# Kernel optimization log

Measured on AMD Instinct MI355X. Metric: run time of the kernel, lower is better.

Reference implementation:

```python
"""One layer of a hybrid diffusion / flow-matching backbone over latent tokens.

Inputs:
  x      (BATCH, SEQ, D_MODEL)      noisy latent tokens (flattened GRID_W-wide latent grid, raster order)
  c      (BATCH, D_MODEL)           per-sample conditioning (timestep + pooled condition)
  ctx    (BATCH, CTX_LEN, D_MODEL)  context tokens, an un-noised prefix sharing the trunk weights
  c_ctx  (D_MODEL,)                 learned constant conditioning vector for the context tokens
  plus per-layer parameters (leading DEPTH axis).
Output:
  (BATCH, SEQ, D_MODEL) latent stream after DEPTH layers.

Each layer: adaLN-modulated sandwich-RMSNorm sub-layers.
  token mixing: one combined input projection, columns split into two parallel head groups
    group A (D_MODEL/2 channels): Conformer convolution module (GLU -> depthwise conv width 31 -> LayerNorm -> swish)
    group B (D_MODEL/2 channels, 8 heads): bidirectional HGRN2 gated linear recurrence with state expansion,
      chunkwise; latent scans start from the final context scan state of the same direction
    concatenation over groups -> one output projection
  channel mixing: squared-ReLU MLP (hidden 4*D_MODEL).
"""
import jax
import jax.numpy as jnp
from jax import lax

D_MODEL = 2048
BATCH = 2
SEQ = 4096
DEPTH = 1

CTX_LEN = 256
D_CONV = D_MODEL // 2
D_REC = D_MODEL // 2
REC_DK = 128
REC_HEADS = D_REC // REC_DK
REC_DV = D_REC // REC_HEADS
REC_CHUNK = 64
CONV_K = 31
D_FF = 4 * D_MODEL
D_IN = 2 * D_CONV + 5 * D_REC
NORM_EPS = 1e-6


def rms_norm(x, w):
    xf = x.astype(jnp.float32)
    y = xf * lax.rsqrt(jnp.mean(xf * xf, axis=-1, keepdims=True) + NORM_EPS)
    return (y * w.astype(jnp.float32)).astype(x.dtype)


def layer_norm(x, w, b):
    xf = x.astype(jnp.float32)
    mu = jnp.mean(xf, axis=-1, keepdims=True)
    var = jnp.mean(jnp.square(xf - mu), axis=-1, keepdims=True)
    y = (xf - mu) * lax.rsqrt(var + NORM_EPS)
    return (y * w.astype(jnp.float32) + b.astype(jnp.float32)).astype(x.dtype)


def modulate(h, shift, scale):
    return h * (1 + scale) + shift


def heads(t):
    return t.reshape(t.shape[:-1] + (REC_HEADS, -1))


def flip(t):
    return jnp.flip(t, axis=1)


def depthwise_conv(u, w, b):
    pad = CONV_K // 2
    y = lax.conv_general_dilated(
        u, w[:, None, :].astype(u.dtype), window_strides=(1,), padding=[(pad, pad)],
        dimension_numbers=("NWC", "WIO", "NWC"), feature_group_count=u.shape[-1])
    return y + b.astype(u.dtype)


def conformer_branch(zc, conv_w, conv_b, ln_w, ln_b):
    a, gt = jnp.split(zc, 2, axis=-1)
    u = a * jax.nn.sigmoid(gt)
    u = depthwise_conv(u, conv_w, conv_b)
    return jax.nn.silu(layer_norm(u, ln_w, ln_b))


def rec_gate(fx, lb):
    f = lb + (1 - lb) * jax.nn.sigmoid(fx.astype(jnp.float32))
    return heads(1 - f), heads(jnp.log(f))


def gla_chunked(q, k, v, logf, s0):
    """S_t = diag(f_t) S_{t-1} + k_t v_t^T, o_t = S_t^T q_t in chunkwise form.
    q, k, logf: (B, L, H, DK) (q may be None); v: (B, L, H, DV); s0: (B, H, DK, DV).
    Returns (o (B, L, H, DV) float32 or None, final state (B, H, DK, DV))."""
    bsz, seq, nh, _ = k.shape
    n = seq // REC_CHUNK

    def blocks(t):
        return t.astype(jnp.float32).reshape(bsz, n, REC_CHUNK, nh, t.shape[-1]).transpose(1, 0, 3, 2, 4)

    kc, vc, gc = blocks(k), blocks(v), blocks(logf)
    b = jnp.cumsum(gc, axis=3)
    b_last = b[:, :, :, -1:, :]
    kv = jnp.einsum("nbhcd,nbhce->nbhde", kc * jnp.exp(b_last - b), vc)
    decay = jnp.exp(b_last[:, :, :, 0, :])

    def step(s, inp):
        dcy, kv_n = inp
        return dcy[..., None] * s + kv_n, s

    s_final, s_in = lax.scan(step, s0.astype(jnp.float32), (decay, kv))
    if q is None:
        return None, s_final
    qc = blocks(q)
    ref = REC_CHUNK // 2 - 1
    b_ref = b[:, :, :, ref:ref + 1, :]
    scores = jnp.einsum("nbhtd,nbhsd->nbhts", qc * jnp.exp(b - b_ref), kc * jnp.exp(b_ref - b))
    mask = jnp.tril(jnp.ones((REC_CHUNK, REC_CHUNK), dtype=bool))
    scores = jnp.where(mask, scores, 0.0)
    o = (jnp.einsum("nbhts,nbhse->nbhte", scores, vc)
         + jnp.einsum("nbhtd,nbhde->nbhte", qc * jnp.exp(b), s_in))
    o = o.transpose(1, 0, 3, 2, 4).reshape(bsz, seq, nh, v.shape[-1])
    return o, s_final


def bidir_hgrn2(q, i, ff, fb, lb, s0_f, s0_b):
    k_f, g_f = rec_gate(ff, lb[0])
    k_b, g_b = rec_gate(fb, lb[1])
    v = heads(i)
    qh = None if q is None else heads(jax.nn.silu(q))
    o_f, s_f = gla_chunked(qh, k_f, v, g_f, s0_f)
    o_b, s_b = gla_chunked(None if qh is None else flip(qh), flip(k_b), flip(v), flip(g_b), s0_b)
    if q is None:
        return None, s_f, s_b
    return o_f + flip(o_b), s_f, s_b


def mixer(h, w_in, w_out, conv_w, conv_b, ln_w, ln_b, lb, rec_norm_w, s0_f, s0_b):
    z = h @ w_in
    zc = z[..., :2 * D_CONV]
    q, g, i, ff, fb = jnp.split(z[..., 2 * D_CONV:], 5, axis=-1)
    u = conformer_branch(zc, conv_w, conv_b, ln_w, ln_b)
    o, s_f, s_b = bidir_hgrn2(q, i, ff, fb, lb, s0_f, s0_b)
    o = rms_norm(o, rec_norm_w.reshape(REC_HEADS, REC_DV)).astype(h.dtype)
    o = o.reshape(h.shape[:-1] + (D_REC,)) * jax.nn.silu(g)
    y = jnp.concatenate([u, o], axis=-1) @ w_out
    return y, s_f, s_b


def context_rec_states(h_ctx, w_in, lb, s0):
    z = h_ctx @ w_in[:, 2 * D_CONV + 2 * D_REC:]
    i, ff, fb = jnp.split(z, 3, axis=-1)
    _, s_f, s_b = bidir_hgrn2(None, i, ff, fb, lb, s0, s0)
    return s_f, s_b


def sq_relu_mlp(h, w_up, w_down):
    return jnp.square(jax.nn.relu(h @ w_up)) @ w_down


def setup_inputs(seed: int = 0) -> dict:
    key = jax.random.key(seed)
    ks = jax.random.split(key, 20)
    D = D_MODEL

    def nrm(k, shape, s):
        return jax.random.normal(k, shape, jnp.float32) * s

    return {
        "x": nrm(ks[0], (BATCH, SEQ, D), 1.0),
        "c": nrm(ks[1], (BATCH, D), 1.0),
        "ctx": nrm(ks[2], (BATCH, CTX_LEN, D), 1.0),
        "c_ctx": nrm(ks[3], (D,), 1.0),
        "w_ada": nrm(ks[4], (DEPTH, D, 6 * D), D ** -0.5),
        "b_ada": nrm(ks[5], (DEPTH, 6 * D), 0.02),
        "mix_pre_w": 1.0 + nrm(ks[6], (DEPTH, D), 0.02),
        "mix_post_w": 1.0 + nrm(ks[7], (DEPTH, D), 0.02),
        "mlp_pre_w": 1.0 + nrm(ks[8], (DEPTH, D), 0.02),
        "mlp_post_w": 1.0 + nrm(ks[9], (DEPTH, D), 0.02),
        "w_in": nrm(ks[10], (DEPTH, D, D_IN), D ** -0.5),
        "conv_w": nrm(ks[11], (DEPTH, CONV_K, D_CONV), CONV_K ** -0.5),
        "conv_b": nrm(ks[12], (DEPTH, D_CONV), 0.02),
        "conv_ln_w": 1.0 + nrm(ks[13], (DEPTH, D_CONV), 0.02),
        "conv_ln_b": nrm(ks[14], (DEPTH, D_CONV), 0.02),
        "rec_lb_logits": nrm(ks[15], (DEPTH + 1, 2, D_REC), 0.1),
        "rec_norm_w": 1.0 + nrm(ks[16], (DEPTH, D_REC), 0.02),
        "w_out": nrm(ks[17], (DEPTH, D_CONV + D_REC, D), (D_CONV + D_REC) ** -0.5),
        "w_up": nrm(ks[18], (DEPTH, D, D_FF), D ** -0.5),
        "w_down": nrm(ks[19], (DEPTH, D_FF, D), D_FF ** -0.5),
    }


def reference(x, c, ctx, c_ctx, w_ada, b_ada, mix_pre_w, mix_post_w, mlp_pre_w, mlp_post_w,
              w_in, conv_w, conv_b, conv_ln_w, conv_ln_b, rec_lb_logits, rec_norm_w,
              w_out, w_up, w_down):
    bsz = x.shape[0]
    lb_all = jnp.cumsum(jax.nn.softmax(rec_lb_logits.astype(jnp.float32), axis=0), axis=0)
    s_zero = jnp.zeros((bsz, REC_HEADS, REC_DK, REC_DV), jnp.float32)
    for l in range(DEPTH):
        mod_x = (jax.nn.silu(c) @ w_ada[l] + b_ada[l])[:, None, :]
        mod_c = jax.nn.silu(c_ctx) @ w_ada[l] + b_ada[l]
        sh1x, sc1x, g1x, sh2x, sc2x, g2x = jnp.split(mod_x, 6, axis=-1)
        sh1c, sc1c, g1c, sh2c, sc2c, g2c = jnp.split(mod_c, 6, axis=-1)
        lb = lb_all[l]

        hc = modulate(rms_norm(ctx, mix_pre_w[l]), sh1c, sc1c)
        if l < DEPTH - 1:
            yc, s_f, s_b = mixer(hc, w_in[l], w_out[l], conv_w[l], conv_b[l], conv_ln_w[l], conv_ln_b[l],
                                 lb, rec_norm_w[l], s_zero, s_zero)
            ctx = ctx + g1c * rms_norm(yc, mix_post_w[l])
            hc2 = modulate(rms_norm(ctx, mlp_pre_w[l]), sh2c, sc2c)
            ctx = ctx + g2c * rms_norm(sq_relu_mlp(hc2, w_up[l], w_down[l]), mlp_post_w[l])
        else:
            s_f, s_b = context_rec_states(hc, w_in[l], lb, s_zero)

        hx = modulate(rms_norm(x, mix_pre_w[l]), sh1x, sc1x)
        yx, _, _ = mixer(hx, w_in[l], w_out[l], conv_w[l], conv_b[l], conv_ln_w[l], conv_ln_b[l],
                         lb, rec_norm_w[l], s_f, s_b)
        x = x + g1x * rms_norm(yx, mix_post_w[l])
        hx2 = modulate(rms_norm(x, mlp_pre_w[l]), sh2x, sc2x)
        x = x + g2x * rms_norm(sq_relu_mlp(hx2, w_up[l], w_down[l]), mlp_post_w[l])
    return x
```

## Files before the change

kernel.hip:

```cpp
#include <hip/hip_runtime.h>
#include <hip/hip_cooperative_groups.h>
#include <cstdio>
#include <cstdint>
namespace cg = cooperative_groups;
namespace pg8 {
#define PG8_LAS __attribute__((address_space(3)))
typedef unsigned short bf16_t;
typedef short bf16x8 __attribute__((ext_vector_type(8)));
typedef float f32x4 __attribute__((ext_vector_type(4)));
typedef unsigned u32x4 __attribute__((ext_vector_type(4)));
constexpr int BM = 256, BK = 64, HALF = 128, HTB = HALF * BK * 2  , STAGE_BYTES = 8 * HTB, NXCD = 8, WGM = 8;

__host__ __device__ __forceinline__ int lds_byte(int r, int c) { const int st = (r >> 4) * 2 + (c >> 5), rr = r & 15, cc = c & 31, ob = rr * 64 + cc * 2; return st * 1024 + (ob ^ (((ob >> 9) & 1) << 5)); }
__host__ __device__ __forceinline__ void stage_rc(int b, int& R, int& C) { const int st = b / 1024, sb = b % 1024, swz = sb ^ (((sb >> 9) & 1) << 5); R = (st >> 1) * 16 + swz / 64; C = (st & 1) * 32 + (swz % 64) / 2; }
__host__ __device__ __forceinline__ int perm32(int rho) { const int n = rho >> 4, i = rho & 15; return 8 * (i >> 2) + 4 * n + (i & 3); }

struct Unit { int pm, pn; };
struct Gemm { const bf16_t* A; const bf16_t* Bt; int M, N, K; };

struct StaticOrder {
    int nM, nN, nwg, G, c;
    __host__ __device__ void init(int M, int N, int G_, int c_) { nM = M / BM; nN = N / BM; nwg = nM * nN; G = G_; c = c_; }
    __host__ __device__ bool next(int i, Unit& u) const {
        const long L = (long)i * G + c; if (L >= nwg) return false;
        int wgid = (int)L; { const int q = nwg / NXCD, r = nwg % NXCD, xcd = wgid % NXCD, off = wgid / NXCD; wgid = (xcd < r ? xcd * (q + 1) : r * (q + 1) + (xcd - r) * q) + off; }
        const int nig = WGM * nN, gid = wgid / nig, fm = gid * WGM, gsz = (nM - fm) < WGM ? (nM - fm) : WGM;
        u.pm = fm + ((wgid % nig) % gsz); u.pn = (wgid % nig) / gsz; return true;
    }
    __device__ __forceinline__ void a_ready(const Unit&) const {}
    __device__ __forceinline__ void done(const Unit&) const {}
};

__device__ __forceinline__ unsigned cvt_pk_bf16(float lo, float hi) { unsigned r; asm volatile("v_cvt_pk_bf16_f32 %0, %1, %2" : "=v"(r) : "v"(lo), "v"(hi)); return r; }
typedef float f32x2 __attribute__((ext_vector_type(2)));
template <int ACT  > struct EpiBf {
    static constexpr bool PERM = true, AFTER_DRAIN = false;
    bf16_t* O; int ldc;
    __device__ __forceinline__ void operator()(const f32x4 (&acc)[2][2][4][2], const Unit& u, int wr, int wc, int fr, int fq) const {
        const int row0 = u.pm * BM + wr * 64 + fr, col0 = u.pn * BM + wc * 32 + 8 * fq;
#pragma unroll
        for (int ai = 0; ai < 2; ++ai)
#pragma unroll
            for (int m = 0; m < 4; ++m) { bf16_t* rowp = O + (size_t)(row0 + ai * HALF + m * 16) * ldc + col0;
#pragma unroll
                for (int bj = 0; bj < 2; ++bj) { f32x4 v0 = acc[ai][bj][m][0], v1 = acc[ai][bj][m][1];
                    if (ACT == 2) {
#pragma unroll
                        for (int e = 0; e < 4; ++e) { float a = fmaxf(v0[e], 0.f), b = fmaxf(v1[e], 0.f); v0[e] = a * a; v1[e] = b * b; } }
                    u32x4 w; w.x = cvt_pk_bf16(v0[0], v0[1]); w.y = cvt_pk_bf16(v0[2], v0[3]); w.z = cvt_pk_bf16(v1[0], v1[1]); w.w = cvt_pk_bf16(v1[2], v1[3]);
                    *(u32x4*)(rowp + bj * HALF) = w; } }
    }
};
struct EpiF32 {
    static constexpr bool PERM = false, AFTER_DRAIN = false;
    float* O; int ldc;
    __device__ __forceinline__ void operator()(const f32x4 (&acc)[2][2][4][2], const Unit& u, int wr, int wc, int fr, int fq) const {
        const int col0 = u.pn * BM + wc * 32 + 4 * fq;
#pragma unroll
        for (int ai = 0; ai < 2; ++ai)
#pragma unroll
            for (int m = 0; m < 4; ++m) { float* rowp = O + (size_t)(u.pm * BM + ai * HALF + wr * 64 + m * 16 + fr) * ldc + col0;
#pragma unroll
                for (int bj = 0; bj < 2; ++bj)
#pragma unroll
                    for (int n = 0; n < 2; ++n) *(f32x4*)(rowp + bj * HALF + n * 16) = acc[ai][bj][m][n]; }
    }
};
struct Sched1 {
    StaticOrder so; int G, c;
    __device__ void init(int G_, int c_) { so.init(8192, 7168, G_, c_); G = G_; c = c_; }
    __device__ bool next(int i, Unit& u) const {
        if (so.next(i, u)) return true;
        const long L = (long)i * G + c - so.nwg; if (L < 0 || L >= 24) return false;
        u.pm = 32 + (int)(L & 1); u.pn = 16 + (int)(L >> 1); return true;
    }
    __device__ __forceinline__ void a_ready(const Unit&) const {}
    __device__ __forceinline__ void done(const Unit&) const {}
};
template <class Epi, class Sched, bool ALIGN_EPI = false, bool SP2 = false>
__device__ __forceinline__ void gemm_phase(PG8_LAS unsigned char* lds, const Gemm g, const Sched& S, const Epi& E) {
    int tid_ = threadIdx.x; asm volatile("" : "+v"(tid_));
    const int tid = tid_, wid = __builtin_amdgcn_readfirstlane(tid >> 6), lane = tid & 63, wr = wid >> 2, wc = wid & 3, fr = lane & 15, fq = lane >> 4;
    const int K = g.K, nt = K / BK;
    unsigned voffA[2], voffB[2];
#pragma unroll
    for (int i = 0; i < 2; ++i) { int R, C; stage_rc(tid * 16 + i * 8192, R, C); const int Rb = Epi::PERM ? ((R & ~31) + perm32(R & 31)) : R;
        voffA[i] = (unsigned)(R * K + C) * 2u; voffB[i] = (unsigned)(Rb * K + C) * 2u; }
    const size_t kstep = (size_t)(BK * 2);
    const size_t hstep = (size_t)HALF * K * 2;
    const size_t tstep = 2 * hstep;
    const unsigned ldsw = (unsigned)wid * 1024u;
    const int aoff = lds_byte(wr * 64 + fr, fq * 8), boff = lds_byte(wc * 32 + fr, fq * 8);
#define PG8_SA(b, h) (((b) * 2 + (h)) * HTB)
#define PG8_SB(b, h) ((4 + (b) * 2 + (h)) * HTB)
#define PG8_STAGE(bufoff, gbase, voff) do { _Pragma("unroll") for (int _i = 0; _i < 2; ++_i) \
        __builtin_amdgcn_global_load_lds((const unsigned*)((const char*)(gbase) + (voff)[_i]), (PG8_LAS unsigned*)(lds + (bufoff) + ldsw + _i * 8192), 16, 0, 0); } while (0)
#define PG8_LDA(dst, b, h) do { _Pragma("unroll") for (int m = 0; m < 4; ++m) _Pragma("unroll") for (int k = 0; k < 2; ++k) dst[m][k] = *(const PG8_LAS bf16x8*)(lds + PG8_SA(b, h) + aoff + m * 2048 + k * 1024); } while (0)
#define PG8_LDB(dst, b, h) do { _Pragma("unroll") for (int n = 0; n < 2; ++n) _Pragma("unroll") for (int k = 0; k < 2; ++k) dst[n][k] = *(const PG8_LAS bf16x8*)(lds + PG8_SB(b, h) + boff + n * 2048 + k * 1024); } while (0)
#define PG8_MMA(ai, bj, At, Bt) do { __builtin_amdgcn_s_setprio(1); _Pragma("unroll") for (int m = 0; m < 4; ++m) _Pragma("unroll") for (int n = 0; n < 2; ++n) _Pragma("unroll") for (int k = 0; k < 2; ++k) \
        acc[ai][bj][m][n] = __builtin_amdgcn_mfma_f32_16x16x32_bf16(Bt[n][k], At[m][k], acc[ai][bj][m][n], 0, 0, 0); __builtin_amdgcn_s_setprio(0); } while (0)
#define PG8_WAIT_V(n) asm volatile("s_waitcnt vmcnt(" #n ")" ::: "memory")
#define PG8_WAIT_L(n) asm volatile("s_waitcnt lgkmcnt(" #n ")" ::: "memory")
#define PG8_BAR __builtin_amdgcn_s_barrier()
#define PG8_SCHED __builtin_amdgcn_sched_barrier(0)
    Unit cur, nxt; int ui = 0;
    if (!S.next(0, cur)) return;
    f32x4 acc[2][2][4][2];
#pragma unroll
    for (int a = 0; a < 2; ++a)
#pragma unroll
        for (int b = 0; b < 2; ++b)
#pragma unroll
            for (int m = 0; m < 4; ++m)
#pragma unroll
                for (int n = 0; n < 2; ++n) acc[a][b][m][n] = (f32x4){0.f, 0.f, 0.f, 0.f};
    bf16x8 At[4][2], B0[2][2], B1[2][2];
    const char* cA = (const char*)g.A + (size_t)cur.pm * tstep; const char* cB = (const char*)g.Bt + (size_t)cur.pn * tstep;
    S.a_ready(cur);
    if constexpr (SP2) {
        PG8_STAGE(PG8_SB(0, 0), cB, voffB); PG8_STAGE(PG8_SB(0, 1), cB + hstep, voffB); PG8_STAGE(PG8_SA(0, 0), cA, voffA); PG8_STAGE(PG8_SA(0, 1), cA + hstep, voffA);
        if (wr == 1) PG8_BAR;
        PG8_WAIT_V(2); PG8_BAR;
        PG8_STAGE(PG8_SB(1, 0), cB + kstep, voffB); PG8_STAGE(PG8_SA(1, 0), cA + kstep, voffA); PG8_STAGE(PG8_SB(1, 1), cB + hstep + kstep, voffB);
        PG8_WAIT_V(6); PG8_BAR;
    } else {
        PG8_STAGE(PG8_SB(0, 0), cB, voffB); PG8_STAGE(PG8_SA(0, 0), cA, voffA); PG8_STAGE(PG8_SB(0, 1), cB + hstep, voffB); PG8_STAGE(PG8_SA(0, 1), cA + hstep, voffA);
        if (wr == 1) PG8_BAR;
        PG8_WAIT_V(4); PG8_BAR;
        PG8_STAGE(PG8_SB(1, 0), cB + kstep, voffB); PG8_STAGE(PG8_SA(1, 0), cA + kstep, voffA); PG8_STAGE(PG8_SB(1, 1), cB + hstep + kstep, voffB);
        PG8_WAIT_V(6); PG8_BAR;
    }
    for (;;) {
        const bool has_next = S.next(ui + 1, nxt);
        const char* nA = has_next ? (const char*)g.A + (size_t)nxt.pm * tstep : cA; const char* nB = has_next ? (const char*)g.Bt + (size_t)nxt.pn * tstep : cB;
        for (int t = 0; t < nt; t += 2) {
            const bool last = (t == nt - 2);
            const char* a1 = cA + (size_t)(t + 1) * kstep;
            const char* a2 = last ? nA : cA + (size_t)(t + 2) * kstep; const char* b2 = last ? nB : cB + (size_t)(t + 2) * kstep;
            const char* a3 = a2 + kstep; const char* b3 = b2 + kstep;
            if (last && has_next) S.a_ready(nxt);
            if constexpr (SP2) {
            PG8_LDB(B0, 0, 0); PG8_LDB(B1, 0, 1); PG8_SCHED; PG8_LDA(At, 0, 0); PG8_STAGE(PG8_SA(1, 1), a1 + hstep, voffA);
            PG8_WAIT_V(8); PG8_WAIT_L(0); PG8_BAR; PG8_MMA(0, 0, At, B0); PG8_MMA(0, 1, At, B1); PG8_BAR; PG8_SCHED;
            PG8_LDA(At, 0, 1); PG8_STAGE(PG8_SB(0, 0), b2, voffB); PG8_STAGE(PG8_SB(0, 1), b2 + hstep, voffB); PG8_STAGE(PG8_SA(0, 0), a2, voffA);
            PG8_WAIT_V(8); PG8_WAIT_L(0); PG8_BAR; PG8_MMA(1, 0, At, B0); PG8_MMA(1, 1, At, B1); PG8_BAR; PG8_SCHED;
            PG8_LDB(B0, 1, 0); PG8_LDB(B1, 1, 1); PG8_SCHED; PG8_LDA(At, 1, 0); PG8_STAGE(PG8_SA(0, 1), a2 + hstep, voffA);
            PG8_WAIT_V(8); PG8_WAIT_L(0); PG8_BAR; PG8_MMA(0, 0, At, B0); PG8_MMA(0, 1, At, B1); PG8_BAR; PG8_SCHED;
            PG8_LDA(At, 1, 1); PG8_STAGE(PG8_SB(1, 0), b3, voffB); PG8_STAGE(PG8_SB(1, 1), b3 + hstep, voffB); PG8_STAGE(PG8_SA(1, 0), a3, voffA);
            PG8_WAIT_V(8); PG8_WAIT_L(0); PG8_BAR; PG8_MMA(1, 0, At, B0); PG8_MMA(1, 1, At, B1); PG8_BAR; PG8_SCHED;
            } else {
            PG8_LDB(B0, 0, 0); PG8_SCHED; PG8_LDA(At, 0, 0); PG8_STAGE(PG8_SA(1, 1), a1 + hstep, voffA);
            PG8_WAIT_L(8); PG8_BAR; PG8_WAIT_L(0); PG8_MMA(0, 0, At, B0); PG8_BAR; PG8_SCHED;
            PG8_LDB(B1, 0, 1); PG8_STAGE(PG8_SB(0, 0), b2, voffB);
            PG8_BAR; PG8_WAIT_L(0); PG8_MMA(0, 1, At, B1); PG8_BAR;
            PG8_LDA(At, 0, 1); PG8_STAGE(PG8_SA(0, 0), a2, voffA);
            PG8_BAR; PG8_WAIT_L(0); PG8_MMA(1, 0, At, B0); PG8_BAR; PG8_SCHED;
            PG8_STAGE(PG8_SB(0, 1), b2 + hstep, voffB);
            PG8_WAIT_V(6); PG8_BAR; PG8_MMA(1, 1, At, B1); PG8_BAR;
            PG8_LDB(B0, 1, 0); PG8_SCHED; PG8_LDA(At, 1, 0); PG8_STAGE(PG8_SA(0, 1), a2 + hstep, voffA);
            PG8_WAIT_L(8); PG8_BAR; PG8_WAIT_L(0); PG8_MMA(0, 0, At, B0); PG8_BAR; PG8_SCHED;
            PG8_LDB(B1, 1, 1); PG8_STAGE(PG8_SB(1, 0), b3, voffB);
            PG8_BAR; PG8_WAIT_L(0); PG8_MMA(0, 1, At, B1); PG8_BAR;
            PG8_LDA(At, 1, 1); PG8_STAGE(PG8_SA(1, 0), a3, voffA);
            PG8_BAR; PG8_WAIT_L(0); PG8_MMA(1, 0, At, B0); PG8_BAR; PG8_SCHED;
            PG8_STAGE(PG8_SB(1, 1), b3 + hstep, voffB);
            PG8_WAIT_V(6); PG8_BAR; PG8_MMA(1, 1, At, B1); PG8_BAR;
            }
        }
        if constexpr (ALIGN_EPI) { if (wr == 0) PG8_BAR; }
        if constexpr (!Epi::AFTER_DRAIN) { E(acc, cur, wr, wc, fr, fq); S.done(cur); }
        if (!has_next) break;
#pragma unroll
        for (int a = 0; a < 2; ++a)
#pragma unroll
            for (int b = 0; b < 2; ++b)
#pragma unroll
                for (int m = 0; m < 4; ++m)
#pragma unroll
                    for (int n = 0; n < 2; ++n) acc[a][b][m][n] = (f32x4){0.f, 0.f, 0.f, 0.f};
        cur = nxt; cA = nA; cB = nB; ++ui;
        if constexpr (ALIGN_EPI) { if (wr == 1) PG8_BAR; }
    }
    PG8_WAIT_V(0);
    if constexpr (!ALIGN_EPI) { if (wr == 0) PG8_BAR; }
    PG8_BAR;
    if constexpr (Epi::AFTER_DRAIN) { E.fused(acc, cur, wr, wc, fr, fq, lds, wid, lane); S.done(cur); }
#undef PG8_SA
#undef PG8_SB
#undef PG8_STAGE
#undef PG8_LDA
#undef PG8_LDB
#undef PG8_MMA
#undef PG8_WAIT_V
#undef PG8_WAIT_L
#undef PG8_BAR
#undef PG8_SCHED
}
}
typedef pg8::bf16_t bf16_t;
typedef pg8::bf16x8 bf16x8;
typedef pg8::f32x4 f32x4;
typedef pg8::u32x4 u32x4;
typedef unsigned u32x2 __attribute__((ext_vector_type(2)));
typedef float f32x2v __attribute__((ext_vector_type(2)));
#define LAS __attribute__((address_space(3)))
constexpr int NW = 8, NT = 512;
constexpr int D = 2048, SEQ = 4096, M = 8192, CTXL = 256, MC = 512, MT = M + MC;
constexpr int DIN = 7168, DFF = 8192, NH = 8;
constexpr int NP = 68;
constexpr int NADA = 6 * D;
constexpr int KSLAB = 16;
constexpr float EPS = 1e-6f;
constexpr size_t MiB = 1u << 20;
constexpr size_t OFF_PART = 0, OFF_MOD = 3 * MiB, OFF_DEC = 4 * MiB, OFF_WIN = 6 * MiB, OFF_WOUT = 34 * MiB, OFF_WUP = 42 * MiB, OFF_WDN = 74 * MiB,
                 OFF_HX = 106 * MiB, OFF_Z = 140 * MiB, OFF_KV = 268 * MiB, WS_END = 336 * MiB;
constexpr int LDS_BYTES = 147456;

struct Args { const float* in[20]; float* out; unsigned char* ws; };

__device__ __forceinline__ float wave_sum(float v) {
#pragma unroll
    for (int o = 1; o < 64; o <<= 1) v += __shfl_xor(v, o);
    return v;
}
__device__ __forceinline__ unsigned f2bf(float f) { unsigned u = __float_as_uint(f); return (u + 0x7fffu + ((u >> 16) & 1u)) >> 16; }
__device__ __forceinline__ unsigned pk2(float lo, float hi) { return f2bf(lo) | (f2bf(hi) << 16); }
__device__ __forceinline__ float bflo(unsigned u) { return __uint_as_float(u << 16); }
__device__ __forceinline__ float bfhi(unsigned u) { return __uint_as_float(u & 0xffff0000u); }
__device__ __forceinline__ float bf1(bf16_t h) { return __uint_as_float((unsigned)h << 16); }
__device__ __forceinline__ float sigm(float x) { return 1.f / (1.f + __expf(-x)); }
__device__ __forceinline__ float silu_(float x) { return x * sigm(x); }

__device__ __forceinline__ void transpose_item(const float* W, int K, int N, bf16_t* WT, float* scr, int item, int lane) {
    const int nblk = N / 32, kb = item / nblk, nb = item % nblk, k0 = 64 * kb, n0 = 32 * nb;
#pragma unroll 8
    for (int i = 0; i < 32; ++i) { const int kk = 2 * i + (lane >> 5); scr[kk * 33 + (lane & 31)] = W[(size_t)(k0 + kk) * N + n0 + (lane & 31)]; }
    asm volatile("s_waitcnt lgkmcnt(0)" ::: "memory");
    const int c = lane & 7;
#pragma unroll
    for (int j = 0; j < 4; ++j) { const int n = (lane >> 3) + 8 * j; const float* s = scr + (8 * c) * 33 + n;
        u32x4 o; o.x = pk2(s[0 * 33], s[1 * 33]); o.y = pk2(s[2 * 33], s[3 * 33]); o.z = pk2(s[4 * 33], s[5 * 33]); o.w = pk2(s[6 * 33], s[7 * 33]);
        *(u32x4*)(WT + (size_t)(n0 + n) * K + k0 + 8 * c) = o; }
    asm volatile("s_waitcnt lgkmcnt(0)" ::: "memory");
}


typedef const __attribute__((address_space(4))) unsigned long long* kargp_t;
__device__ __forceinline__ kargp_t kargp() { kargp_t p = (kargp_t)__builtin_amdgcn_kernarg_segment_ptr(); asm volatile("" : "+s"(p)); return p; }
#define KIN(i) ((const float*)kp[i])
#define PHASE_PTRS \
    kargp_t kp = kargp(); float* out = (float*)kp[20]; unsigned char* ws = (unsigned char*)kp[21]; \
    float* PART = (float*)(ws + OFF_PART); float* MOD = (float*)(ws + OFF_MOD); float* DEC = (float*)(ws + OFF_DEC); \
    bf16_t* WinT = (bf16_t*)(ws + OFF_WIN); bf16_t* WoutT = (bf16_t*)(ws + OFF_WOUT); bf16_t* WupT = (bf16_t*)(ws + OFF_WUP); bf16_t* WdnT = (bf16_t*)(ws + OFF_WDN); \
    bf16_t* HX = (bf16_t*)(ws + OFF_HX); bf16_t* YCAT = HX; bf16_t* Z = (bf16_t*)(ws + OFF_Z); bf16_t* HID = Z; \
    bf16_t* KV = (bf16_t*)(ws + OFF_KV); float* Y = (float*)(ws + OFF_KV); \
    (void)out; (void)PART; (void)MOD; (void)DEC; (void)WinT; (void)WoutT; (void)WupT; (void)WdnT; (void)HX; (void)YCAT; (void)Z; (void)HID; (void)KV; (void)Y;

__device__ __forceinline__ int zrow_of(int p, int b, int j) { return p < 4 ? (M + b * CTXL + p * 64 + j) : (b * SEQ + (p - 4) * 64 + j); }

__global__ void __launch_bounds__(NT, 2) fwd_mega(Args args) {
    extern __shared__ __attribute__((aligned(16))) unsigned char lds[];
    cg::grid_group grid = cg::this_grid();
    const int tid = threadIdx.x, lane = tid & 63, wave = __builtin_amdgcn_readfirstlane(tid >> 6);
    const int G = gridDim.x, bid = blockIdx.x;
    const int gw = bid * NW + wave, NGW = G * NW;
    LAS unsigned char* ldsl = (LAS unsigned char*)lds;

    {
        PHASE_PTRS
        const float* cvec = KIN(1);
        const float* cctx = KIN(3);
        const float* w_ada = KIN(4);
        const float* w_in = KIN(10);
        const float* w_out = KIN(17);
        const float* w_up = KIN(18);
        const float* w_down = KIN(19);
        float* red = (float*)lds;
        for (int bt = bid; bt < 48 * KSLAB; bt += G) {
            const int cgp = bt % 48, ks = bt / 48, k0 = ks * 128 + wave * 16;
            const float* wp = w_ada + (size_t)k0 * NADA + cgp * 256 + lane * 4;
            f32x4 wv[16];
#pragma unroll
            for (int i = 0; i < 16; ++i) wv[i] = *(const f32x4*)(wp + (size_t)i * NADA);
            f32x4 a0 = {0.f, 0.f, 0.f, 0.f}, a1 = a0, a2 = a0;
#pragma unroll
            for (int i = 0; i < 16; ++i) { const float s0 = silu_(cvec[k0 + i]), s1 = silu_(cvec[D + k0 + i]), s2 = silu_(cctx[k0 + i]);
                a0 += wv[i] * s0; a1 += wv[i] * s1; a2 += wv[i] * s2; }
            *(f32x4*)(red + (wave * 3 + 0) * 256 + lane * 4) = a0; *(f32x4*)(red + (wave * 3 + 1) * 256 + lane * 4) = a1; *(f32x4*)(red + (wave * 3 + 2) * 256 + lane * 4) = a2;
            __syncthreads();
            for (int idx = tid; idx < 768; idx += NT) { const int r = idx >> 8, col = idx & 255; float s = 0.f;
#pragma unroll
                for (int w = 0; w < 8; ++w) s += red[(w * 3 + r) * 256 + col];
                PART[(size_t)(ks * 3 + r) * NADA + cgp * 256 + col] = s; }
            __syncthreads();
        }
        float* scr = (float*)(lds + wave * 16384);
        constexpr int I_IN = (D / 64) * (DIN / 32), I_OUT = (D / 64) * (D / 32), I_UP = (D / 64) * (DFF / 32), I_DN = (DFF / 64) * (D / 32);
        for (int it = gw; it < I_IN + I_OUT + I_UP + I_DN; it += NGW) {
            int r = it;
            if (r < I_IN) { transpose_item(w_in, D, DIN, WinT, scr, r, lane); continue; } r -= I_IN;
            if (r < I_OUT) { transpose_item(w_out, D, D, WoutT, scr, r, lane); continue; } r -= I_OUT;
            if (r < I_UP) { transpose_item(w_up, D, DFF, WupT, scr, r, lane); continue; } r -= I_UP;
            transpose_item(w_down, DFF, D, WdnT, scr, r, lane);
        }
    }
    grid.sync();
    {
        PHASE_PTRS
        const float* x = KIN(0);
        const float* ctx = KIN(2);
        const float* b_ada = KIN(5);
        const float* mix_pre_w = KIN(6);
        for (int idx = bid * NT + tid; idx < 3 * NADA; idx += G * NT) { const int r = idx / NADA, n = idx % NADA; float s = b_ada[n];
#pragma unroll
            for (int k = 0; k < KSLAB; ++k) s += PART[(size_t)(k * 3 + r) * NADA + n];
            MOD[idx] = s; }
        float* msh = (float*)lds;
        const int rows_per_blk = M / G;
        const int r0 = bid * rows_per_blk, myb = r0 / SEQ;
        for (int idx = tid; idx < 4 * D; idx += NT) { const int which = idx / (2 * D), n = idx % (2 * D), r = which ? 2 : myb; float s = b_ada[n];
#pragma unroll
            for (int k = 0; k < KSLAB; ++k) s += PART[(size_t)(k * 3 + r) * NADA + n];
            msh[idx] = s; }
        __syncthreads();
        const int nlat = rows_per_blk, nctx = MC / G;
        for (int rr = wave; rr < nlat + nctx; rr += NW) {
            const bool isc = rr >= nlat;
            const int row = isc ? (bid * nctx + rr - nlat) : (r0 + rr);
            const float* xr = isc ? ctx + (size_t)row * D : x + (size_t)row * D;
            const float* ms = msh + (isc ? 2 * D : 0);
            f32x4 v[8]; float ss = 0.f;
#pragma unroll
            for (int j = 0; j < 8; ++j) { v[j] = *(const f32x4*)(xr + lane * 4 + 256 * j); ss += (v[j][0] * v[j][0] + v[j][1] * v[j][1]) + (v[j][2] * v[j][2] + v[j][3] * v[j][3]); }
            const float rstd = rsqrtf(wave_sum(ss) * (1.f / D) + EPS);
            bf16_t* orow = HX + (size_t)(isc ? M + row : row) * D;
#pragma unroll
            for (int j = 0; j < 8; ++j) { const int col = lane * 4 + 256 * j; const f32x4 w = *(const f32x4*)(mix_pre_w + col);
                const f32x4 sh = *(const f32x4*)(ms + col), sc = *(const f32x4*)(ms + D + col);
                f32x4 h = (v[j] * rstd * w) * (sc + 1.f) + sh;
                u32x2 o; o.x = pk2(h[0], h[1]); o.y = pk2(h[2], h[3]); *(u32x2*)(orow + col) = o; }
        }
    }
    grid.sync();
    {
        PHASE_PTRS
        pg8::Gemm g{HX, WinT, MT, DIN, D}; pg8::Sched1 S; S.init(G, bid);
        pg8::EpiBf<0> E{Z, DIN};
        pg8::gemm_phase<pg8::EpiBf<0>, pg8::Sched1, true, true>(ldsl, g, S, E);
    }
    grid.sync();
    {
        PHASE_PTRS
        const float* x = KIN(0);
        const float* conv_w = KIN(11);
        const float* conv_b = KIN(12);
        const float* conv_ln_w = KIN(13);
        const float* conv_ln_b = KIN(14);
        const int c0 = 2 * tid;
        float w0[31], w1[31];
#pragma unroll
        for (int k = 0; k < 31; ++k) { const f32x2v t = *(const f32x2v*)(conv_w + k * 1024 + c0); w0[k] = t.x; w1[k] = t.y; }
        const f32x2v cb = *(const f32x2v*)(conv_b + c0), lw = *(const f32x2v*)(conv_ln_w + c0), lbv = *(const f32x2v*)(conv_ln_b + c0);
        float* red = (float*)lds;
        for (int it = bid; it < 512; it += G) {
            const int b = it >> 8, t0 = (it & 255) * 16;
            float a0[16], a1[16];
#pragma unroll
            for (int j = 0; j < 16; ++j) { a0[j] = 0.f; a1[j] = 0.f; }
#pragma unroll
            for (int ti = 0; ti < 46; ++ti) {
                const int t = t0 - 15 + ti; const bool ok = (t >= 0) && (t < SEQ); const int tc = t < 0 ? 0 : (t >= SEQ ? SEQ - 1 : t);
                const bf16_t* zr = Z + (size_t)(b * SEQ + tc) * DIN + c0;
                const unsigned av = *(const unsigned*)zr, gv = *(const unsigned*)(zr + 1024);
                const float msk = ok ? 1.f : 0.f;
                const float u0 = bflo(av) * sigm(bflo(gv)) * msk, u1 = bfhi(av) * sigm(bfhi(gv)) * msk;
#pragma unroll
                for (int j = 0; j < 16; ++j) { const int k = ti - j; if (k >= 0 && k <= 30) { a0[j] += w0[k] * u0; a1[j] += w1[k] * u1; } }
            }
            __syncthreads();
#pragma unroll
            for (int j = 0; j < 16; ++j) { a0[j] += cb.x; a1[j] += cb.y; const float s = wave_sum(a0[j] + a1[j]); if (lane == 0) red[wave * 16 + j] = s; }
            __syncthreads();
            float mean[16];
#pragma unroll
            for (int j = 0; j < 16; ++j) { float s = 0.f;
#pragma unroll
                for (int w = 0; w < 8; ++w) s += red[w * 16 + j];
                mean[j] = s * (1.f / 1024.f); }
#pragma unroll
            for (int j = 0; j < 16; ++j) { a0[j] -= mean[j]; a1[j] -= mean[j]; const float q = wave_sum(a0[j] * a0[j] + a1[j] * a1[j]); if (lane == 0) red[128 + wave * 16 + j] = q; }
            __syncthreads();
#pragma unroll
            for (int j = 0; j < 16; ++j) { float q = 0.f;
#pragma unroll
                for (int w = 0; w < 8; ++w) q += red[128 + w * 16 + j];
                const float rstd = rsqrtf(q * (1.f / 1024.f) + EPS);
                const float y0 = silu_(a0[j] * rstd * lw.x + lbv.x), y1 = silu_(a1[j] * rstd * lw.y + lbv.y);
                *(unsigned*)(YCAT + (size_t)(b * SEQ + t0 + j) * D + c0) = pk2(y0, y1); }
        }
    }
    {
        PHASE_PTRS
        const float* x = KIN(0);
        const float* lb_logits = KIN(15);
        bf16_t* KT = (bf16_t*)(lds + 4096);
        bf16_t* VT = (bf16_t*)(lds + 4096 + 18432);
        float* TOT = (float*)(lds + 4096 + 36864);
        const int dk = tid & 127, qt = tid >> 7;
        for (int it = bid; it < 32 * NP; it += G) {
            const int h = it & 7, p = (it >> 3) % NP, db = (it >> 3) / NP, d = db >> 1, b = db & 1;
            const int chain = db * 8 + h;
            const float l0 = lb_logits[d * 1024 + h * 128 + dk], l1 = lb_logits[2048 + d * 1024 + h * 128 + dk];
            const float lbd = 1.f / (1.f + __expf(l1 - l0));
            float g[16], kk[16];
            float run = 0.f;
#pragma unroll
            for (int i = 0; i < 16; ++i) { const float zf = bf1(Z[(size_t)zrow_of(p, b, qt * 16 + i) * DIN + 5120 + d * 1024 + h * 128 + dk]);
                const float f = lbd + (1.f - lbd) * sigm(zf); kk[i] = 1.f - f; run += logf(f); g[i] = run; }
            __syncthreads();
            TOT[qt * 128 + dk] = run;
            {
                const int j = tid >> 3, c8 = tid & 7;
                const bf16_t* vp = Z + (size_t)zrow_of(p, b, j) * DIN + 4096 + h * 128 + c8 * 16;
                const u32x4 v0 = *(const u32x4*)vp, v1 = *(const u32x4*)(vp + 8);
                const unsigned vv[8] = {v0.x, v0.y, v0.z, v0.w, v1.x, v1.y, v1.z, v1.w};
#pragma unroll
                for (int e = 0; e < 8; ++e) { VT[(c8 * 16 + 2 * e) * 72 + j] = (bf16_t)(vv[e] & 0xffffu); VT[(c8 * 16 + 2 * e + 1) * 72 + j] = (bf16_t)(vv[e] >> 16); }
            }
            __syncthreads();
            const float T0 = TOT[dk], T1 = TOT[128 + dk], T2 = TOT[256 + dk], T3 = TOT[384 + dk];
            const float tall = (T0 + T1) + (T2 + T3);
            float before = 0.f; if (qt > 0) before += T0; if (qt > 1) before += T1; if (qt > 2) before += T2;
            const float after = tall - before - run;
#pragma unroll
            for (int i = 0; i < 16; ++i) { const float gi = g[i] - (i ? g[i - 1] : 0.f);
                const float e = d == 0 ? (run - g[i]) + after : (g[i] - gi) + before;
                KT[dk * 72 + qt * 16 + i] = (bf16_t)f2bf(kk[i] * __expf(e)); }
            if (qt == 0) DEC[(size_t)(chain * NP + p) * 128 + dk] = __expf(tall);
            __syncthreads();
            {
                const int fr = lane & 15, fq = lane >> 4;
                bf16x8 a[2];
#pragma unroll
                for (int k2 = 0; k2 < 2; ++k2) a[k2] = *(const bf16x8*)(KT + (16 * wave + fr) * 72 + k2 * 32 + fq * 8);
                bf16_t* kvb = KV + (size_t)(chain * NP + p) * 16384;
#pragma unroll
                for (int tl = 0; tl < 8; ++tl) { f32x4 acc = {0.f, 0.f, 0.f, 0.f};
#pragma unroll
                    for (int k2 = 0; k2 < 2; ++k2) { const bf16x8 bb = *(const bf16x8*)(VT + (tl * 16 + fr) * 72 + k2 * 32 + fq * 8); acc = __builtin_amdgcn_mfma_f32_16x16x32_bf16(a[k2], bb, acc, 0, 0, 0); }
                    u32x2 o; o.x = pk2(acc[0], acc[1]); o.y = pk2(acc[2], acc[3]);
                    *(u32x2*)(kvb + (tl * 16 + fr) * 128 + 16 * wave + fq * 4) = o; }
            }
        }
    }
    grid.sync();
    {
        PHASE_PTRS
        const float* x = KIN(0);
        for (int gi = bid * NT + tid; gi < 32 * 4096; gi += G * NT) {
            const int chain = gi >> 12, e4 = (gi & 4095) * 4, d = chain >> 4, dk0 = e4 & 127;
            bf16_t* kvc = KV + (size_t)chain * NP * 16384 + e4; const float* decc = DEC + (size_t)chain * NP * 128 + dk0;
            f32x4 s = {0.f, 0.f, 0.f, 0.f};
#pragma unroll 1
            for (int n0 = 0; n0 < NP; n0 += 17) {
                u32x2 kvv[17]; f32x4 dc[17];
#pragma unroll
                for (int i = 0; i < 17; ++i) { const int n = n0 + i; const int pp = d == 0 ? n : (n < 4 ? 3 - n : 71 - n);
                    kvv[i] = *(const u32x2*)(kvc + (size_t)pp * 16384); dc[i] = *(const f32x4*)(decc + pp * 128); }
#pragma unroll
                for (int i = 0; i < 17; ++i) { const int n = n0 + i; const int pp = d == 0 ? n : (n < 4 ? 3 - n : 71 - n);
                    if (pp >= 4) { u32x2 o; o.x = pk2(s[0], s[1]); o.y = pk2(s[2], s[3]); *(u32x2*)(kvc + (size_t)pp * 16384) = o; }
                    const f32x4 kvf = {bflo(kvv[i].x), bfhi(kvv[i].x), bflo(kvv[i].y), bfhi(kvv[i].y)};
                    s = dc[i] * s + kvf; }
            }
        }
    }
    grid.sync();
    {
        PHASE_PTRS
        const float* x = KIN(0);
        const float* lb_logits = KIN(15);
        const float* rec_norm_w = KIN(16);
        bf16_t* QS = (bf16_t*)(lds);
        bf16_t* KS = (bf16_t*)(lds + 17408);
        bf16_t* QE = (bf16_t*)(lds + 2 * 17408);
        bf16_t* SI = (bf16_t*)(lds + 3 * 17408);
        bf16_t* VT = (bf16_t*)(lds + 3 * 17408 + 34816);
        bf16_t* SC = (bf16_t*)(lds + 3 * 17408 + 34816 + 18432);
        float* TOT = (float*)(lds + 3 * 17408 + 34816 + 18432 + 9216);
        float* SSQ = TOT + 512;
        const int dk = tid & 127, qt = tid >> 7, fr = lane & 15, fq = lane >> 4;
        const int tr = (wave & 3) * 16, hh = wave >> 2;
        for (int it = bid; it < 2 * 64 * 8; it += G) {
            const int h = it & 7, m = (it >> 3) & 63, b = it >> 9;
            const int row0 = b * SEQ + m * 64;
            f32x4 oacc[4];
#pragma unroll
            for (int tl = 0; tl < 4; ++tl) oacc[tl] = (f32x4){0.f, 0.f, 0.f, 0.f};
#pragma unroll 1
            for (int d = 0; d < 2; ++d) {
                const int chain = (d * 2 + b) * 8 + h;
                const float l0 = lb_logits[d * 1024 + h * 128 + dk], l1 = lb_logits[2048 + d * 1024 + h * 128 + dk];
                const float lbd = 1.f / (1.f + __expf(l1 - l0));
                float g[16], kk[16], qq[16];
                float run = 0.f;
#pragma unroll
                for (int i = 0; i < 16; ++i) { const bf16_t* zr = Z + (size_t)(row0 + qt * 16 + i) * DIN + h * 128 + dk;
                    const float zf = bf1(zr[5120 + d * 1024]); qq[i] = silu_(bf1(zr[2048]));
                    const float f = lbd + (1.f - lbd) * sigm(zf); kk[i] = 1.f - f; run += logf(f); g[i] = run; }
                __syncthreads();
                TOT[qt * 128 + dk] = run;
                if (d == 0) {
                    const int j = tid >> 3, c8 = tid & 7;
                    const bf16_t* vp = Z + (size_t)(row0 + j) * DIN + 4096 + h * 128 + c8 * 16;
                    const u32x4 v0 = *(const u32x4*)vp, v1 = *(const u32x4*)(vp + 8);
                    const unsigned vv[8] = {v0.x, v0.y, v0.z, v0.w, v1.x, v1.y, v1.z, v1.w};
#pragma unroll
                    for (int e = 0; e < 8; ++e) { VT[(c8 * 16 + 2 * e) * 72 + j] = (bf16_t)(vv[e] & 0xffffu); VT[(c8 * 16 + 2 * e + 1) * 72 + j] = (bf16_t)(vv[e] >> 16); }
                }
                {
                    const bf16_t* sp = KV + (size_t)(chain * NP + 4 + m) * 16384;
#pragma unroll
                    for (int i = 0; i < 4; ++i) { const int idx = tid + i * NT, r = idx >> 4, c = (idx & 15) * 8; *(u32x4*)(SI + r * 136 + c) = *(const u32x4*)(sp + r * 128 + c); }
                }
                __syncthreads();
                const float T0 = TOT[dk], T1 = TOT[128 + dk], T2 = TOT[256 + dk], T3 = TOT[384 + dk];
                float before = 0.f; if (qt > 0) before += T0; if (qt > 1) before += T1; if (qt > 2) before += T2;
                const float tall = (T0 + T1) + (T2 + T3), after = tall - before - run;
                const float bref = d == 0 ? (T0 + T1) : (T2 + T3);
#pragma unroll
                for (int i = 0; i < 16; ++i) { const float gi = g[i] - (i ? g[i - 1] : 0.f);
                    const float bj = d == 0 ? before + g[i] : (run - g[i] + gi) + after;
                    const int j = qt * 16 + i;
                    QS[j * 136 + dk] = (bf16_t)f2bf(qq[i] * __expf(bj - bref));
                    KS[j * 136 + dk] = (bf16_t)f2bf(kk[i] * __expf(bref - bj));
                    QE[j * 136 + dk] = (bf16_t)f2bf(qq[i] * __expf(bj)); }
                __syncthreads();
                {
                    bf16x8 a[4];
#pragma unroll
                    for (int k4 = 0; k4 < 4; ++k4) a[k4] = *(const bf16x8*)(QS + (tr + fr) * 136 + k4 * 32 + fq * 8);
#pragma unroll
                    for (int st = 0; st < 2; ++st) { const int s0 = (hh * 2 + st) * 16; f32x4 acc = {0.f, 0.f, 0.f, 0.f};
#pragma unroll
                        for (int k4 = 0; k4 < 4; ++k4) { const bf16x8 bb = *(const bf16x8*)(KS + (s0 + fr) * 136 + k4 * 32 + fq * 8); acc = __builtin_amdgcn_mfma_f32_16x16x32_bf16(a[k4], bb, acc, 0, 0, 0); }
#pragma unroll
                        for (int jj = 0; jj < 4; ++jj) { const int t = tr + fq * 4 + jj, s = s0 + fr; const bool keep = d == 0 ? (s <= t) : (s >= t);
                            SC[t * 72 + s] = (bf16_t)f2bf(keep ? acc[jj] : 0.f); } }
                }
                __syncthreads();
                {
                    bf16x8 aS[2], aE[4];
#pragma unroll
                    for (int k2 = 0; k2 < 2; ++k2) aS[k2] = *(const bf16x8*)(SC + (tr + fr) * 72 + k2 * 32 + fq * 8);
#pragma unroll
                    for (int k4 = 0; k4 < 4; ++k4) aE[k4] = *(const bf16x8*)(QE + (tr + fr) * 136 + k4 * 32 + fq * 8);
#pragma unroll
                    for (int tl = 0; tl < 4; ++tl) { const int dv0 = (hh * 4 + tl) * 16;
#pragma unroll
                        for (int k2 = 0; k2 < 2; ++k2) { const bf16x8 bb = *(const bf16x8*)(VT + (dv0 + fr) * 72 + k2 * 32 + fq * 8); oacc[tl] = __builtin_amdgcn_mfma_f32_16x16x32_bf16(aS[k2], bb, oacc[tl], 0, 0, 0); }
#pragma unroll
                        for (int k4 = 0; k4 < 4; ++k4) { const bf16x8 bb = *(const bf16x8*)(SI + (dv0 + fr) * 136 + k4 * 32 + fq * 8); oacc[tl] = __builtin_amdgcn_mfma_f32_16x16x32_bf16(aE[k4], bb, oacc[tl], 0, 0, 0); } }
                }
            }
            float ssq[4];
#pragma unroll
            for (int jj = 0; jj < 4; ++jj) { float s = 0.f;
#pragma unroll
                for (int tl = 0; tl < 4; ++tl) s += oacc[tl][jj] * oacc[tl][jj];
                s += __shfl_xor(s, 1); s += __shfl_xor(s, 2); s += __shfl_xor(s, 4); s += __shfl_xor(s, 8); ssq[jj] = s; }
            if (fr == 0) {
#pragma unroll
                for (int jj = 0; jj < 4; ++jj) SSQ[hh * 64 + tr + fq * 4 + jj] = ssq[jj]; }
            __syncthreads();
#pragma unroll
            for (int jj = 0; jj < 4; ++jj) { const int t = tr + fq * 4 + jj; const float rstd = rsqrtf((SSQ[t] + SSQ[64 + t]) * (1.f / 128.f) + EPS);
#pragma unroll
                for (int tl = 0; tl < 4; ++tl) { const int dv = (hh * 4 + tl) * 16 + fr;
                    const float gz = bf1(Z[(size_t)(row0 + t) * DIN + 3072 + h * 128 + dv]);
                    const float o = oacc[tl][jj] * rstd * rec_norm_w[h * 128 + dv] * silu_(gz);
                    YCAT[(size_t)(row0 + t) * D + 1024 + h * 128 + dv] = (bf16_t)f2bf(o); } }
        }
    }
    grid.sync();
    {
        PHASE_PTRS
        pg8::Gemm g{YCAT, WoutT, M, D, D}; pg8::StaticOrder S; S.init(M, D, G, bid);
        pg8::EpiF32 E{Y, D};
        pg8::gemm_phase<pg8::EpiF32, pg8::StaticOrder, true, true>(ldsl, g, S, E);
    }
    grid.sync();
    {
        PHASE_PTRS
        const float* x = KIN(0);
        const float* mix_post_w = KIN(7);
        const float* mlp_pre_w = KIN(8);
        for (int row = gw; row < M; row += NGW) {
            const int b = row / SEQ; const float* md = MOD + (size_t)b * NADA;
            const float* yr = Y + (size_t)row * D; const float* xr = x + (size_t)row * D; float* orow = out + (size_t)row * D; bf16_t* hrow = HX + (size_t)row * D;
            f32x4 v[8]; float ss = 0.f;
#pragma unroll
            for (int j = 0; j < 8; ++j) { v[j] = *(const f32x4*)(yr + lane * 4 + 256 * j); ss += (v[j][0] * v[j][0] + v[j][1] * v[j][1]) + (v[j][2] * v[j][2] + v[j][3] * v[j][3]); }
            const float rstd = rsqrtf(wave_sum(ss) * (1.f / D) + EPS);
            float ss2 = 0.f;
#pragma unroll
            for (int j = 0; j < 8; ++j) { const int col = lane * 4 + 256 * j;
                const f32x4 xv = *(const f32x4*)(xr + col), w = *(const f32x4*)(mix_post_w + col), g1 = *(const f32x4*)(md + 2 * D + col);
                v[j] = xv + g1 * (v[j] * rstd * w);
                *(f32x4*)(orow + col) = v[j];
                ss2 += (v[j][0] * v[j][0] + v[j][1] * v[j][1]) + (v[j][2] * v[j][2] + v[j][3] * v[j][3]); }
            const float rstd2 = rsqrtf(wave_sum(ss2) * (1.f / D) + EPS);
#pragma unroll
            for (int j = 0; j < 8; ++j) { const int col = lane * 4 + 256 * j;
                const f32x4 w = *(const f32x4*)(mlp_pre_w + col), sh = *(const f32x4*)(md + 3 * D + col), sc = *(const f32x4*)(md + 4 * D + col);
                const f32x4 hv = (v[j] * rstd2 * w) * (sc + 1.f) + sh;
                u32x2 o; o.x = pk2(hv[0], hv[1]); o.y = pk2(hv[2], hv[3]); *(u32x2*)(hrow + col) = o; }
        }
    }
    grid.sync();
    {
        PHASE_PTRS
        pg8::Gemm g{HX, WupT, M, DFF, D}; pg8::StaticOrder S; S.init(M, DFF, G, bid);
        pg8::EpiBf<2> E{HID, DFF};
        pg8::gemm_phase<pg8::EpiBf<2>, pg8::StaticOrder, true, true>(ldsl, g, S, E);
    }
    grid.sync();
    {
        PHASE_PTRS
        pg8::Gemm g{HID, WdnT, M, D, DFF}; pg8::StaticOrder S; S.init(M, D, G, bid);
        pg8::EpiF32 E{Y, D};
        pg8::gemm_phase<pg8::EpiF32, pg8::StaticOrder, true, true>(ldsl, g, S, E);
    }
    grid.sync();
    {
        PHASE_PTRS
        const float* mlp_post_w = KIN(9);
        for (int row = gw; row < M; row += NGW) {
            const int b = row / SEQ; const float* md = MOD + (size_t)b * NADA;
            const float* yr = Y + (size_t)row * D; float* orow = out + (size_t)row * D;
            f32x4 v[8]; float ss = 0.f;
#pragma unroll
            for (int j = 0; j < 8; ++j) { v[j] = *(const f32x4*)(yr + lane * 4 + 256 * j); ss += (v[j][0] * v[j][0] + v[j][1] * v[j][1]) + (v[j][2] * v[j][2] + v[j][3] * v[j][3]); }
            const float rstd = rsqrtf(wave_sum(ss) * (1.f / D) + EPS);
#pragma unroll
            for (int j = 0; j < 8; ++j) { const int col = lane * 4 + 256 * j;
                const f32x4 xv = *(const f32x4*)(orow + col), w = *(const f32x4*)(mlp_post_w + col), g2 = *(const f32x4*)(md + 5 * D + col);
                *(f32x4*)(orow + col) = xv + g2 * (v[j] * rstd * w); }
        }
    }
}

extern "C" void kernel_launch(void* const* d_in, const int* in_sizes, int n_in, void* d_out, int out_size, void* d_ws, size_t ws_size, hipStream_t stream) {
    static int grid = 0;
    if (grid == 0) {
        if (n_in != 20 || out_size != M * D || ws_size < WS_END) { fprintf(stderr, "kernel_launch: unexpected shapes (n_in %d out %d ws %zu)\n", n_in, out_size, ws_size); grid = -1; return; }
        int dev = 0, cus = 0, per_cu = 0;
        hipGetDevice(&dev); hipDeviceGetAttribute(&cus, hipDeviceAttributeMultiprocessorCount, dev);
        hipFuncSetAttribute((const void*)fwd_mega, hipFuncAttributeMaxDynamicSharedMemorySize, LDS_BYTES);
        hipOccupancyMaxActiveBlocksPerMultiprocessor(&per_cu, (const void*)fwd_mega, NT, LDS_BYTES);
        if (per_cu < 1) { fprintf(stderr, "kernel_launch: occupancy query says %d blocks per CU\n", per_cu); per_cu = 1; }
        grid = cus * 1;
        if (grid > 256) grid = 256;
        (void)hipGetLastError();
    }
    if (grid < 0) return;
    Args a{};
    for (int i = 0; i < 20; ++i) a.in[i] = (const float*)d_in[i];
    a.out = (float*)d_out; a.ws = (unsigned char*)d_ws;
    void* kargs[] = {&a};
    hipError_t e = hipLaunchCooperativeKernel((const void*)fwd_mega, dim3(grid), dim3(NT), kargs, LDS_BYTES, stream);
    if (e != hipSuccess) fprintf(stderr, "cooperative launch failed: %s (grid %d)\n", hipGetErrorString(e), grid);
}
```

Before: 1.531 ms.

## Replace cooperative grid.sync with hierarchical per-XCD atomic barrier

Swaps every cg grid.sync in the fused megakernel for a custom two-level barrier. Blocks first arrive on a counter for their own XCD, and the last arriver on each XCD then joins a top-level counter across XCDs. The goal is to cut barrier latency and cross-die atomic traffic across roughly ten grid-wide syncs. It adds a memset of the control block before each launch, spin loops with sleep and a timeout escape, and a risk of correctness bugs if the fences are wrong or the timeout fires.

```diff
diff --git a/kernel.hip b/kernel.hip
--- a/kernel.hip
+++ b/kernel.hip
@@ -212,6 +212,7 @@
 constexpr int KSLAB = 16;
 constexpr float EPS = 1e-6f;
 constexpr size_t MiB = 1u << 20;
+constexpr size_t OFF_CTL = 5 * MiB + 512 * 1024, CTL_BYTES = 16384;
 constexpr size_t OFF_PART = 0, OFF_MOD = 3 * MiB, OFF_DEC = 4 * MiB, OFF_WIN = 6 * MiB, OFF_WOUT = 34 * MiB, OFF_WUP = 42 * MiB, OFF_WDN = 74 * MiB,
                  OFF_HX = 106 * MiB, OFF_Z = 140 * MiB, OFF_KV = 268 * MiB, WS_END = 336 * MiB;
 constexpr int LDS_BYTES = 147456;
@@ -258,13 +259,89 @@
 
 __device__ __forceinline__ int zrow_of(int p, int b, int j) { return p < 4 ? (M + b * CTXL + p * 64 + j) : (b * SEQ + (p - 4) * 64 + j); }
 
+#define XB_TMO      128
+#define XB_XCNT(j)  (256  + 64 * (j))
+#define XB_XSUB(j)  (1280 + 64 * (j))
+#define XB_XGEN(j)  (2304 + 64 * (j))
+#define XB_TOP      3328
+#define XB_TOPGEN   3392
+#define XCD_BAR_WORDS 3456
+#define XB_SPIN_CAP (1u << 18)
+
+__device__ __forceinline__ unsigned xb_ld(unsigned* p)              { return __hip_atomic_load(p, __ATOMIC_RELAXED, __HIP_MEMORY_SCOPE_AGENT); }
+__device__ __forceinline__ unsigned xb_add(unsigned* p, unsigned v) { return __hip_atomic_fetch_add(p, v, __ATOMIC_RELAXED, __HIP_MEMORY_SCOPE_AGENT); }
+__device__ __forceinline__ unsigned xb_xcc_id() { return (unsigned)__builtin_amdgcn_s_getreg((3 << 11) | 20) & 0xFu; }
+#define XB_SPIN(cond, bar) do { unsigned _sp = 0; while (cond) { __builtin_amdgcn_s_sleep(1); \
+    if ((++_sp & 255u) == 0u) { if (xb_ld(&(bar)[XB_TMO])) break; if (_sp > XB_SPIN_CAP) { atomicAdd(&(bar)[XB_TMO], 1u); break; } } } } while (0)
+
+struct XcdBarrier {
+    unsigned* bar; unsigned x;
+    volatile LAS unsigned* st;
+};
+
+__device__ __forceinline__ XcdBarrier xcd_barrier_post(unsigned* bar, volatile LAS unsigned* st) {
+    XcdBarrier b; b.bar = bar; b.x = xb_xcc_id(); b.st = st;
+    if (threadIdx.x == 0) (void)xb_add(&bar[XB_XCNT(b.x)], 1u);
+    return b;
+}
+__device__ __forceinline__ void xcd_barrier_complete(unsigned* bar, unsigned x, unsigned& nloc, unsigned& nx) {
+    const unsigned G = gridDim.x * gridDim.y * gridDim.z;
+    unsigned sum, cnt, mine, sp = 0u;
+    for (;;) {
+        sum = 0u; cnt = 0u; mine = 0u;
+#pragma unroll
+        for (unsigned j = 0; j < 16; ++j) { const unsigned c = xb_ld(&bar[XB_XCNT(j)]); sum += c; cnt += (c > 0u) ? 1u : 0u; mine = (j == x) ? c : mine; }
+        if (sum == G) break;
+        __builtin_amdgcn_s_sleep(1);
+        if ((++sp & 255u) == 0u) { if (xb_ld(&bar[XB_TMO])) break; if (sp > XB_SPIN_CAP) { atomicAdd(&bar[XB_TMO], 1u); break; } }
+    }
+    nloc = mine > 0u ? mine : 1u; nx = cnt > 0u ? cnt : 1u;
+}
+
+__device__ __forceinline__ void xcd_barrier(const XcdBarrier& b) {
+    asm volatile("s_waitcnt vmcnt(0)" ::: "memory");
+    __syncthreads();
+    if (threadIdx.x == 0) {
+        unsigned* bar = b.bar;
+        __builtin_amdgcn_s_waitcnt(0);
+        unsigned nloc = b.st[0], nx = b.st[1];
+        if (nloc == 0u) { xcd_barrier_complete(bar, b.x, nloc, nx); b.st[0] = nloc; b.st[1] = nx; }
+        const unsigned old = xb_add(&bar[XB_XSUB(b.x)], 1u);
+        const unsigned gen = old / nloc;
+        if (old + 1u == (gen + 1u) * nloc) {
+            __builtin_amdgcn_fence(__ATOMIC_RELEASE, "agent");
+            asm volatile("s_waitcnt vmcnt(0)" ::: "memory");
+            const unsigned og = xb_add(&bar[XB_TOP], 1u);
+            const unsigned tg = og / nx;
+            if (og + 1u == (tg + 1u) * nx) xb_add(&bar[XB_TOPGEN], 1u);
+            else XB_SPIN(xb_ld(&bar[XB_TOPGEN]) == tg, bar);
+            __builtin_amdgcn_fence(__ATOMIC_ACQUIRE, "agent");
+            xb_add(&bar[XB_XGEN(b.x)], 1u);
+            asm volatile("s_waitcnt vmcnt(0)" ::: "memory");
+        } else {
+            XB_SPIN(xb_ld(&bar[XB_XGEN(b.x)]) == gen, bar);
+            __builtin_amdgcn_fence(__ATOMIC_ACQUIRE, "agent");
+            asm volatile("s_waitcnt vmcnt(0)" ::: "memory");
+        }
+    }
+    __syncthreads();
+}
+
+
 __global__ void __launch_bounds__(NT, 2) fwd_mega(Args args) {
     extern __shared__ __attribute__((aligned(16))) unsigned char lds[];
-    cg::grid_group grid = cg::this_grid();
     const int tid = threadIdx.x, lane = tid & 63, wave = __builtin_amdgcn_readfirstlane(tid >> 6);
     const int G = gridDim.x, bid = blockIdx.x;
     const int gw = bid * NW + wave, NGW = G * NW;
     LAS unsigned char* ldsl = (LAS unsigned char*)lds;
+    XcdBarrier bar;
+    {
+        volatile LAS unsigned* st = (volatile LAS unsigned*)(ldsl + LDS_BYTES - 16);
+        if (tid < 4) st[tid] = 0u;
+        __syncthreads();
+        kargp_t kp0 = kargp();
+        bar = xcd_barrier_post((unsigned*)((unsigned char*)kp0[21] + OFF_CTL), st);
+    }
 
     {
         PHASE_PTRS
@@ -304,7 +381,7 @@
             transpose_item(w_down, DFF, D, WdnT, scr, r, lane);
         }
     }
-    grid.sync();
+    xcd_barrier(bar);
     {
         PHASE_PTRS
         const float* x = KIN(0);
@@ -341,14 +418,14 @@
                 u32x2 o; o.x = pk2(h[0], h[1]); o.y = pk2(h[2], h[3]); *(u32x2*)(orow + col) = o; }
         }
     }
-    grid.sync();
+    xcd_barrier(bar);
     {
         PHASE_PTRS
         pg8::Gemm g{HX, WinT, MT, DIN, D}; pg8::Sched1 S; S.init(G, bid);
         pg8::EpiBf<0> E{Z, DIN};
         pg8::gemm_phase<pg8::EpiBf<0>, pg8::Sched1, true, true>(ldsl, g, S, E);
     }
-    grid.sync();
+    xcd_barrier(bar);
     {
         PHASE_PTRS
         const float* x = KIN(0);
@@ -453,7 +530,7 @@
             }
         }
     }
-    grid.sync();
+    xcd_barrier(bar);
     {
         PHASE_PTRS
         const float* x = KIN(0);
@@ -475,7 +552,7 @@
             }
         }
     }
-    grid.sync();
+    xcd_barrier(bar);
     {
         PHASE_PTRS
         const float* x = KIN(0);
@@ -582,14 +659,14 @@
                     YCAT[(size_t)(row0 + t) * D + 1024 + h * 128 + dv] = (bf16_t)f2bf(o); } }
         }
     }
-    grid.sync();
+    xcd_barrier(bar);
     {
         PHASE_PTRS
         pg8::Gemm g{YCAT, WoutT, M, D, D}; pg8::StaticOrder S; S.init(M, D, G, bid);
         pg8::EpiF32 E{Y, D};
         pg8::gemm_phase<pg8::EpiF32, pg8::StaticOrder, true, true>(ldsl, g, S, E);
     }
-    grid.sync();
+    xcd_barrier(bar);
     {
         PHASE_PTRS
         const float* x = KIN(0);
@@ -617,21 +694,21 @@
                 u32x2 o; o.x = pk2(hv[0], hv[1]); o.y = pk2(hv[2], hv[3]); *(u32x2*)(hrow + col) = o; }
         }
     }
-    grid.sync();
+    xcd_barrier(bar);
     {
         PHASE_PTRS
         pg8::Gemm g{HX, WupT, M, DFF, D}; pg8::StaticOrder S; S.init(M, DFF, G, bid);
         pg8::EpiBf<2> E{HID, DFF};
         pg8::gemm_phase<pg8::EpiBf<2>, pg8::StaticOrder, true, true>(ldsl, g, S, E);
     }
-    grid.sync();
+    xcd_barrier(bar);
     {
         PHASE_PTRS
         pg8::Gemm g{HID, WdnT, M, D, DFF}; pg8::StaticOrder S; S.init(M, D, G, bid);
         pg8::EpiF32 E{Y, D};
         pg8::gemm_phase<pg8::EpiF32, pg8::StaticOrder, true, true>(ldsl, g, S, E);
     }
-    grid.sync();
+    xcd_barrier(bar);
     {
         PHASE_PTRS
         const float* mlp_post_w = KIN(9);
@@ -667,6 +744,7 @@
     Args a{};
     for (int i = 0; i < 20; ++i) a.in[i] = (const float*)d_in[i];
     a.out = (float*)d_out; a.ws = (unsigned char*)d_ws;
+    if (hipMemsetAsync((char*)d_ws + OFF_CTL, 0, CTL_BYTES, stream) != hipSuccess) { fprintf(stderr, "kernel_launch: memset failed\n"); return; }
     void* kargs[] = {&a};
     hipError_t e = hipLaunchCooperativeKernel((const void*)fwd_mega, dim3(grid), dim3(NT), kargs, LDS_BYTES, stream);
     if (e != hipSuccess) fprintf(stderr, "cooperative launch failed: %s (grid %d)\n", hipGetErrorString(e), grid);
```

Result: faster. 1.278 ms (-16.6%).
